# Performance work log

Measured on AMD Instinct MI355X. Metric: run time of the kernel, lower is better.

The kernel has to match this reference:

```python
import math
import jax, jax.numpy as jnp
from jax import lax
import numpy as np

D_MODEL = 1024
BATCH = 2
SEQ = 16384
DEPTH = 4

N_MEM = 256
EPS = 1e-5
N_EVEN = (DEPTH + 1) // 2
N_ODD = DEPTH // 2

SSD_HEADS = 16
SSD_HEAD_DIM = 64
SSD_INNER = SSD_HEADS * SSD_HEAD_DIM
SSD_GROUPS = 2
SSD_STATE = 64
SSD_CONV = 4
SSD_CHUNK = 128
SSD_XBC = SSD_INNER + 2 * SSD_GROUPS * SSD_STATE

GLA_HEADS = 4
GLA_KEY = D_MODEL // 2
GLA_VAL = D_MODEL
GLA_HK = GLA_KEY // GLA_HEADS
GLA_HV = GLA_VAL // GLA_HEADS
GLA_RANK = 16
GLA_TAU = 16.0
GLA_CHUNK = 64

IN_SPLITS = (SSD_INNER, SSD_XBC, SSD_HEADS, GLA_KEY, GLA_KEY, GLA_VAL, GLA_RANK, GLA_VAL)
IN_WIDTH = sum(IN_SPLITS)
MIX_WIDTH = SSD_INNER + GLA_VAL

DIFF_HEADS = 8
DIFF_HEAD_DIM = 64
DIFF_V_DIM = 2 * DIFF_HEAD_DIM
DIFF_QK = DIFF_HEADS * 2 * DIFF_HEAD_DIM
DIFF_QKV = 2 * DIFF_QK + DIFF_HEADS * DIFF_V_DIM
Q_BLOCK = 128

X_HEADS = 4
X_HEAD_DIM = D_MODEL // X_HEADS

D_FF = 4 * D_MODEL


def rmsnorm(x, w):
    xf = x.astype(jnp.float32)
    y = xf * lax.rsqrt(jnp.mean(xf * xf, axis=-1, keepdims=True) + EPS)
    return (y * w.astype(jnp.float32)).astype(x.dtype)


def causal_dwconv(x, w, b):
    k = w.shape[0]
    y = lax.conv_general_dilated(
        x, w[:, None, :].astype(x.dtype), window_strides=(1,), padding=[(k - 1, 0)],
        dimension_numbers=("NWC", "WIO", "NWC"), feature_group_count=x.shape[-1])
    return y + b.astype(x.dtype)


def to_chunks(t, size):
    b, l = t.shape[:2]
    return jnp.moveaxis(t.reshape(b, l // size, size, *t.shape[2:]), 1, 0)


def from_chunks(t):
    nc, b, q = t.shape[:3]
    return jnp.moveaxis(t, 0, 1).reshape(b, nc * q, *t.shape[3:])


def ssd_chunked(x, dt, a, bmat, cmat):
    f32 = jnp.float32
    b, l, h, p = x.shape
    g, n = bmat.shape[2:]
    e = h // g
    xdt = (x.astype(f32) * dt.astype(f32)[..., None]).reshape(b, l, g, e, p)
    loga = (dt.astype(f32) * a.astype(f32)).reshape(b, l, g, e)
    mask = jnp.tril(jnp.ones((SSD_CHUNK, SSD_CHUNK), dtype=bool))[None, :, :, None, None]

    def step(state, inp):
        xc, ac, bc, cc = inp
        cum = jnp.cumsum(ac, axis=1)
        seg = cum[:, :, None] - cum[:, None, :]
        decay = jnp.exp(jnp.where(mask, seg, -jnp.inf))
        scores = jnp.einsum("bqgn,bsgn->bqsg", cc, bc)
        y = jnp.einsum("bqsg,bqsge,bsgep->bqgep", scores, decay, xc)
        y = y + jnp.einsum("bqgn,bgepn->bqgep", cc, state) * jnp.exp(cum)[..., None]
        last = cum[:, -1]
        wts = jnp.exp(last[:, None] - cum)
        state = state * jnp.exp(last)[..., None, None] + jnp.einsum("bsge,bsgep,bsgn->bgepn", wts, xc, bc)
        return state, y

    state0 = jnp.zeros((b, g, e, p, n), f32)
    inputs = (to_chunks(xdt, SSD_CHUNK), to_chunks(loga, SSD_CHUNK),
              to_chunks(bmat.astype(f32), SSD_CHUNK), to_chunks(cmat.astype(f32), SSD_CHUNK))
    _, ys = lax.scan(step, state0, inputs)
    return from_chunks(ys).reshape(b, l, h, p).astype(x.dtype)


def gla_chunked(q, k, v, logg):
    f32 = jnp.float32
    b, l, h, dk = q.shape
    dv = v.shape[-1]
    mask = jnp.tril(jnp.ones((GLA_CHUNK, GLA_CHUNK), dtype=bool))[None, :, :, None, None]

    def step(s_state, inp):
        qc, kc, vc, gc = inp
        cum = jnp.cumsum(gc, axis=1)
        seg = cum[:, :, None] - cum[:, None, :]
        decay = jnp.exp(jnp.where(mask, seg, -jnp.inf))
        scores = jnp.einsum("bqhk,bshk,bqshk->bqsh", qc, kc, decay)
        o = jnp.einsum("bqsh,bshv->bqhv", scores, vc)
        o = o + jnp.einsum("bqhk,bhkv->bqhv", qc * jnp.exp(cum), s_state)
        last = cum[:, -1]
        s_state = s_state * jnp.exp(last)[..., None] + jnp.einsum(
            "bshk,bshv->bhkv", kc * jnp.exp(last[:, None] - cum), vc)
        return s_state, o

    s0 = jnp.zeros((b, h, dk, dv), f32)
    inputs = tuple(to_chunks(t.astype(f32), GLA_CHUNK) for t in (q, k, v, logg))
    _, os_ = lax.scan(step, s0, inputs)
    return from_chunks(os_).astype(v.dtype)


def ssd_gla_mixer(h, w_in, conv_w, conv_b, dt_bias, a_log, d_skip, ssd_norm, gla_w2, gla_b, gla_norm, w_out):
    b, l, _ = h.shape
    proj = h @ w_in
    z, xbc, dt, q, k, v, glr, r = jnp.split(proj, list(np.cumsum(IN_SPLITS)[:-1]), axis=-1)

    xbc = jax.nn.silu(causal_dwconv(xbc, conv_w, conv_b))
    xs, bm, cm = jnp.split(xbc, [SSD_INNER, SSD_INNER + SSD_GROUPS * SSD_STATE], axis=-1)
    xs = xs.reshape(b, l, SSD_HEADS, SSD_HEAD_DIM)
    bm = bm.reshape(b, l, SSD_GROUPS, SSD_STATE)
    cm = cm.reshape(b, l, SSD_GROUPS, SSD_STATE)
    dt = jax.nn.softplus((dt + dt_bias).astype(jnp.float32))
    a = -jnp.exp(a_log.astype(jnp.float32))
    y = ssd_chunked(xs, dt, a, bm, cm) + d_skip[:, None] * xs
    y = y.reshape(b, l, SSD_INNER) * jax.nn.silu(z)
    y = rmsnorm(y.reshape(b, l, SSD_GROUPS, SSD_INNER // SSD_GROUPS),
                ssd_norm.reshape(SSD_GROUPS, SSD_INNER // SSD_GROUPS)).reshape(b, l, SSD_INNER)

    q = q.reshape(b, l, GLA_HEADS, GLA_HK) * (GLA_HK ** -0.5)
    k = k.reshape(b, l, GLA_HEADS, GLA_HK)
    v = v.reshape(b, l, GLA_HEADS, GLA_HV)
    logg = jax.nn.log_sigmoid((glr @ gla_w2 + gla_b).astype(jnp.float32)) / GLA_TAU
    logg = logg.reshape(b, l, GLA_HEADS, GLA_HK)
    o = gla_chunked(q, k, v, logg)
    o = rmsnorm(o, gla_norm).reshape(b, l, GLA_VAL) * jax.nn.silu(r)

    return jnp.concatenate([y, o], axis=-1) @ w_out


def alibi_slopes(n):
    start = 2.0 ** (-8.0 / n)
    return np.array([start ** (i + 1) for i in range(n)], dtype=np.float32)


def diff_attention(h, w_qkv, lam_q1, lam_k1, lam_q2, lam_k2, subln, w_o, lambda_init):
    f32 = jnp.float32
    b, l, _ = h.shape
    qkv = h @ w_qkv
    q, k, v = jnp.split(qkv, [DIFF_QK, 2 * DIFF_QK], axis=-1)
    q = q.reshape(b, l, DIFF_HEADS, 2, DIFF_HEAD_DIM) * (DIFF_HEAD_DIM ** -0.5)
    k = k.reshape(b, l, DIFF_HEADS, 2, DIFF_HEAD_DIM)
    v = v.reshape(b, l, DIFF_HEADS, DIFF_V_DIM)
    lam = (jnp.exp(jnp.sum(lam_q1.astype(f32) * lam_k1.astype(f32)))
           - jnp.exp(jnp.sum(lam_q2.astype(f32) * lam_k2.astype(f32))) + lambda_init)
    slopes = jnp.asarray(alibi_slopes(DIFF_HEADS))[:, None, None]
    nb = l // Q_BLOCK
    qb = jnp.moveaxis(q.reshape(b, nb, Q_BLOCK, DIFF_HEADS, 2, DIFF_HEAD_DIM), 1, 0)
    kpos = jnp.arange(l)

    def block(args):
        qblk, i = args
        qpos = i * Q_BLOCK + jnp.arange(Q_BLOCK)
        dist = (qpos[:, None] - kpos[None, :]).astype(f32)
        bias = jnp.where(dist >= 0, -slopes * dist, -jnp.inf)
        s = jnp.einsum("bqhmd,bkhmd->bhmqk", qblk, k).astype(f32) + bias[None, :, None]
        p = jax.nn.softmax(s, axis=-1)
        attn = p[:, :, 0] - lam * p[:, :, 1]
        return jnp.einsum("bhqk,bkhv->bqhv", attn.astype(v.dtype), v)

    o = from_chunks(lax.map(block, (qb, jnp.arange(nb))))
    o = rmsnorm(o, subln) * (1.0 - lambda_init)
    return o.reshape(b, l, DIFF_HEADS * DIFF_V_DIM) @ w_o


def cross_attention(h, mem_n, wq, wkv, wo):
    b, l, _ = h.shape
    m = mem_n.shape[1]
    q = (h @ wq).reshape(b, l, X_HEADS, X_HEAD_DIM)
    k, v = jnp.split(mem_n @ wkv, 2, axis=-1)
    k = k.reshape(b, m, X_HEADS, X_HEAD_DIM)
    v = v.reshape(b, m, X_HEADS, X_HEAD_DIM)
    s = jnp.einsum("bqhd,bmhd->bhqm", q, k).astype(jnp.float32) * (X_HEAD_DIM ** -0.5)
    p = jax.nn.softmax(s, axis=-1)
    o = jnp.einsum("bhqm,bmhd->bqhd", p.astype(v.dtype), v)
    return o.reshape(b, l, D_MODEL) @ wo


def sq_relu_mlp(h, w1, w2):
    return jnp.square(jax.nn.relu(h @ w1)) @ w2


def setup_inputs(seed: int = 0) -> dict:
    key = jax.random.key(seed)
    ks = iter(jax.random.split(key, 40))

    def nrm(shape, scale):
        return jax.random.normal(next(ks), shape, jnp.float32) * scale

    def gain(shape):
        return 1.0 + nrm(shape, 0.02)

    x = nrm((BATCH, SEQ, D_MODEL), 1.0)
    mem = nrm((BATCH, N_MEM, D_MODEL), 1.0)
    ev_norm = gain((N_EVEN, D_MODEL))
    ev_w_in = nrm((N_EVEN, D_MODEL, IN_WIDTH), D_MODEL ** -0.5)
    ev_conv_w = nrm((N_EVEN, SSD_CONV, SSD_XBC), SSD_CONV ** -0.5)
    ev_conv_b = nrm((N_EVEN, SSD_XBC), 0.01)
    dt0 = jnp.exp(jax.random.uniform(next(ks), (N_EVEN, SSD_HEADS), jnp.float32,
                                     minval=math.log(1e-3), maxval=math.log(1e-1)))
    ev_dt_bias = dt0 + jnp.log(-jnp.expm1(-dt0))
    ev_a_log = jnp.log(jax.random.uniform(next(ks), (N_EVEN, SSD_HEADS), jnp.float32, minval=1.0, maxval=16.0))
    ev_d_skip = gain((N_EVEN, SSD_HEADS))
    ev_ssd_norm = gain((N_EVEN, SSD_INNER))
    ev_gla_w2 = nrm((N_EVEN, GLA_RANK, GLA_KEY), GLA_RANK ** -0.5)
    ev_gla_b = nrm((N_EVEN, GLA_KEY), 0.1)
    ev_gla_norm = gain((N_EVEN, GLA_HV))
    ev_w_out = nrm((N_EVEN, MIX_WIDTH, D_MODEL), MIX_WIDTH ** -0.5)
    od_norm = gain((N_ODD, D_MODEL))
    od_w_qkv = nrm((N_ODD, D_MODEL, DIFF_QKV), D_MODEL ** -0.5)
    od_lam_q1 = nrm((N_ODD, DIFF_HEAD_DIM), 0.1)
    od_lam_k1 = nrm((N_ODD, DIFF_HEAD_DIM), 0.1)
    od_lam_q2 = nrm((N_ODD, DIFF_HEAD_DIM), 0.1)
    od_lam_k2 = nrm((N_ODD, DIFF_HEAD_DIM), 0.1)
    od_subln = gain((N_ODD, DIFF_V_DIM))
    od_w_o = nrm((N_ODD, DIFF_HEADS * DIFF_V_DIM, D_MODEL), (DIFF_HEADS * DIFF_V_DIM) ** -0.5)
    xa_norm = gain((DEPTH, D_MODEL))
    xa_mem_norm = gain((DEPTH, D_MODEL))
    xa_wq = nrm((DEPTH, D_MODEL, D_MODEL), D_MODEL ** -0.5)
    xa_wkv = nrm((DEPTH, D_MODEL, 2 * D_MODEL), D_MODEL ** -0.5)
    xa_wo = nrm((DEPTH, D_MODEL, D_MODEL), D_MODEL ** -0.5)
    mlp_norm = gain((DEPTH, D_MODEL))
    mlp_w1 = nrm((DEPTH, D_MODEL, D_FF), D_MODEL ** -0.5)
# ... rest of the reference not shown
```

## Files before the change

### kernel.hip

```cpp
#include <hip/hip_runtime.h>
#include <hip/hip_cooperative_groups.h>
#include <cstdio>
#include <cstdint>
#include <cmath>
namespace cg = cooperative_groups;

namespace pg8 {
#define PG8_LAS __attribute__((address_space(3)))
typedef unsigned short bf16_t;
typedef short bf16x8 __attribute__((ext_vector_type(8)));
typedef float f32x4 __attribute__((ext_vector_type(4)));
typedef unsigned u32x4 __attribute__((ext_vector_type(4)));
constexpr int BM = 256, BK = 64, HALF = 128, HTB = HALF * BK * 2, STAGE_BYTES = 8 * HTB, NXCD = 8, WGM = 8;

__host__ __device__ __forceinline__ int lds_byte(int r, int c) { const int st = (r >> 4) * 2 + (c >> 5), rr = r & 15, cc = c & 31, ob = rr * 64 + cc * 2; return st * 1024 + (ob ^ (((ob >> 9) & 1) << 5)); }
__host__ __device__ __forceinline__ void stage_rc(int b, int& R, int& C) { const int st = b / 1024, sb = b % 1024, swz = sb ^ (((sb >> 9) & 1) << 5); R = (st >> 1) * 16 + swz / 64; C = (st & 1) * 32 + (swz % 64) / 2; }
__host__ __device__ __forceinline__ int perm32(int rho) { const int n = rho >> 4, i = rho & 15; return 8 * (i >> 2) + 4 * n + (i & 3); }

struct Unit { int pm, pn; };
struct Gemm { const bf16_t* A; const bf16_t* Bt; int M, N, K, lda, ldb; long a_pn, b_pn, b_b; int pm_per_b; };

struct StaticOrder {
    int nM, nN, nwg, G, c;
    __host__ __device__ void init(int M, int N, int G_, int c_) { nM = M / BM; nN = N / BM; nwg = nM * nN; G = G_; c = c_; }
    __host__ __device__ bool next(int i, Unit& u) const {
        const long L = (long)i * G + c; if (L >= nwg) return false;
        int wgid = (int)L; { const int q = nwg / NXCD, r = nwg % NXCD, xcd = wgid % NXCD, off = wgid / NXCD; wgid = (xcd < r ? xcd * (q + 1) : r * (q + 1) + (xcd - r) * q) + off; }
        const int nig = WGM * nN, gid = wgid / nig, fm = gid * WGM, gsz = (nM - fm) < WGM ? (nM - fm) : WGM;
        u.pm = fm + ((wgid % nig) % gsz); u.pn = (wgid % nig) / gsz; return true;
    }
    __device__ __forceinline__ void ptrs(const Unit& u, const Gemm& g, const char*& a, const char*& b) const {
        a = (const char*)(g.A + (size_t)u.pm * BM * g.lda + (size_t)u.pn * g.a_pn);
        b = (const char*)(g.Bt + (size_t)u.pn * g.b_pn + (size_t)(u.pm / g.pm_per_b) * g.b_b);
    }
    __device__ __forceinline__ void a_ready(const Unit&) const {}
    __device__ __forceinline__ void done(const Unit&) const {}
};

__device__ __forceinline__ unsigned cvt_pk_bf16(float lo, float hi) { unsigned r; asm volatile("v_cvt_pk_bf16_f32 %0, %1, %2" : "=v"(r) : "v"(lo), "v"(hi)); return r; }

__device__ __forceinline__ float rstd16(const float* p) {
    const f32x4 a = *(const f32x4*)p, b = *(const f32x4*)(p + 4), c = *(const f32x4*)(p + 8), d = *(const f32x4*)(p + 12);
    const float s = (((a[0] + a[1]) + (a[2] + a[3])) + ((b[0] + b[1]) + (b[2] + b[3]))) + (((c[0] + c[1]) + (c[2] + c[3])) + ((d[0] + d[1]) + (d[2] + d[3])));
    return rsqrtf(s * (1.f / 1024.f) + 1e-5f);
}
struct EpiU {
    static constexpr bool PERM = true, AFTER_DRAIN = false;
    int mode;
    bf16_t* O; int ldc; int act; int scale_cols; float scale;
    float* small_out; int small_pn;
    float* ssq; const float* nssq; int nmode;
    const float* base; const bf16_t* baseb; bf16_t* outb;
    __device__ __forceinline__ void operator()(const f32x4 (&acc)[2][2][4][2], const Unit& u, int wr, int wc, int fr, int fq) const {
        const int row0 = u.pm * BM + wr * 64 + fr; const int col0 = u.pn * BM + wc * 32 + 8 * fq;
        if (mode == 0) {
            if (small_out && u.pn == small_pn) {
                if (wc == 0) {
#pragma unroll
                    for (int ai = 0; ai < 2; ++ai)
#pragma unroll
                        for (int m = 0; m < 4; ++m) { const int rr = row0 + ai * HALF + m * 16; const float rsc = (nmode == 1) ? rstd16(nssq + (size_t)rr * 16) : 1.f;
                            float* p = small_out + (size_t)rr * 32 + 8 * fq; *(f32x4*)p = acc[ai][0][m][0] * rsc; *(f32x4*)(p + 4) = acc[ai][0][m][1] * rsc; }
                }
                return;
            }
            f32x4 csc[2][2];
#pragma unroll
            for (int bj = 0; bj < 2; ++bj)
#pragma unroll
                for (int e = 0; e < 4; ++e) { csc[bj][0][e] = (nmode == 2) ? rstd16(nssq + (size_t)(col0 + bj * HALF + e) * 16) : 1.f; csc[bj][1][e] = (nmode == 2) ? rstd16(nssq + (size_t)(col0 + bj * HALF + 4 + e) * 16) : 1.f; }
#pragma unroll
            for (int ai = 0; ai < 2; ++ai)
#pragma unroll
                for (int m = 0; m < 4; ++m) { bf16_t* rowp = O + (size_t)(row0 + ai * HALF + m * 16) * ldc + col0;
                    const float rsc = (nmode == 1) ? rstd16(nssq + (size_t)(row0 + ai * HALF + m * 16) * 16) : 1.f;
#pragma unroll
                    for (int bj = 0; bj < 2; ++bj) { f32x4 v0 = acc[ai][bj][m][0] * rsc * csc[bj][0], v1 = acc[ai][bj][m][1] * rsc * csc[bj][1];
                        if (act == 1) {
#pragma unroll
                            for (int e = 0; e < 4; ++e) { float t0 = fmaxf(v0[e], 0.f), t1 = fmaxf(v1[e], 0.f); v0[e] = t0 * t0; v1[e] = t1 * t1; } }
                        const float sc = (col0 + bj * HALF < scale_cols) ? scale : 1.f;
                        v0 = v0 * sc; v1 = v1 * sc; u32x4 w; w.x = cvt_pk_bf16(v0[0], v0[1]); w.y = cvt_pk_bf16(v0[2], v0[3]); w.z = cvt_pk_bf16(v1[0], v1[1]); w.w = cvt_pk_bf16(v1[2], v1[3]);
                        *(u32x4*)(rowp + bj * HALF) = w; } }
        } else {
#pragma unroll
            for (int ai = 0; ai < 2; ++ai)
#pragma unroll
                for (int m = 0; m < 4; ++m) { const size_t off = (size_t)(row0 + ai * HALF + m * 16) * ldc + col0; float ss = 0.f;
#pragma unroll
                    for (int bj = 0; bj < 2; ++bj) { f32x4 b0, b1;
                        if (baseb) { const u32x4 wv = *(const u32x4*)(baseb + off + bj * HALF);
                            b0 = (f32x4){__builtin_bit_cast(float, wv.x << 16), __builtin_bit_cast(float, wv.x & 0xffff0000u), __builtin_bit_cast(float, wv.y << 16), __builtin_bit_cast(float, wv.y & 0xffff0000u)};
                            b1 = (f32x4){__builtin_bit_cast(float, wv.z << 16), __builtin_bit_cast(float, wv.z & 0xffff0000u), __builtin_bit_cast(float, wv.w << 16), __builtin_bit_cast(float, wv.w & 0xffff0000u)}; }
                        else { const float* bp = base + off + bj * HALF; b0 = *(const f32x4*)bp; b1 = *(const f32x4*)(bp + 4); }
                        const f32x4 x0 = b0 + acc[ai][bj][m][0], x1 = b1 + acc[ai][bj][m][1];
                        u32x4 w; w.x = cvt_pk_bf16(x0[0], x0[1]); w.y = cvt_pk_bf16(x0[2], x0[3]); w.z = cvt_pk_bf16(x1[0], x1[1]); w.w = cvt_pk_bf16(x1[2], x1[3]);
                        *(u32x4*)(outb + off + bj * HALF) = w;
                        ss += (x0[0] * x0[0] + x0[1] * x0[1]) + (x0[2] * x0[2] + x0[3] * x0[3]) + (x1[0] * x1[0] + x1[1] * x1[1]) + (x1[2] * x1[2] + x1[3] * x1[3]); }
                    ss += __shfl_xor(ss, 16); ss += __shfl_xor(ss, 32);
                    if (fq == 0) ssq[(size_t)(row0 + ai * HALF + m * 16) * 16 + u.pn * 4 + wc] = ss;
                }
        }
    }
};

template <class Epi, class Sched, bool ALIGN_EPI = false, bool SP2 = false>
__device__ __forceinline__ void gemm_phase(PG8_LAS unsigned char* lds, const Gemm g, const Sched& S, const Epi& E, const int tid) {
    const int wid = __builtin_amdgcn_readfirstlane(tid >> 6), lane = tid & 63, wr = wid >> 2, wc = wid & 3, fr = lane & 15, fq = lane >> 4;
    const int K = g.K, nt = K / BK;
    unsigned voffA[2], voffB[2];
#pragma unroll
    for (int i = 0; i < 2; ++i) { int R, C; stage_rc(tid * 16 + i * 8192, R, C); const int Rb = Epi::PERM ? ((R & ~31) + perm32(R & 31)) : R;
        voffA[i] = (unsigned)(R * g.lda + C) * 2u; voffB[i] = (unsigned)(Rb * g.ldb + C) * 2u; }
    const size_t kstep = (size_t)(BK * 2);
    const size_t hstepA = (size_t)HALF * g.lda * 2, hstepB = (size_t)HALF * g.ldb * 2;
    const unsigned ldsw = (unsigned)wid * 1024u;
    const int aoff = lds_byte(wr * 64 + fr, fq * 8), boff = lds_byte(wc * 32 + fr, fq * 8);
#define PG8_SA(b, h) (((b) * 2 + (h)) * HTB)
#define PG8_SB(b, h) ((4 + (b) * 2 + (h)) * HTB)
#define PG8_STAGE(bufoff, gbase, voff) do { _Pragma("unroll") for (int _i = 0; _i < 2; ++_i) \
        __builtin_amdgcn_global_load_lds((const unsigned*)((const char*)(gbase) + (voff)[_i]), (PG8_LAS unsigned*)(lds + (bufoff) + ldsw + _i * 8192), 16, 0, 0); } while (0)
#define PG8_LDA(dst, b, h) do { _Pragma("unroll") for (int m = 0; m < 4; ++m) _Pragma("unroll") for (int k = 0; k < 2; ++k) dst[m][k] = *(const PG8_LAS bf16x8*)(lds + PG8_SA(b, h) + aoff + m * 2048 + k * 1024); } while (0)
#define PG8_LDB(dst, b, h) do { _Pragma("unroll") for (int n = 0; n < 2; ++n) _Pragma("unroll") for (int k = 0; k < 2; ++k) dst[n][k] = *(const PG8_LAS bf16x8*)(lds + PG8_SB(b, h) + boff + n * 2048 + k * 1024); } while (0)
#define PG8_MMA(ai, bj, At, Bt) do { __builtin_amdgcn_s_setprio(1); _Pragma("unroll") for (int m = 0; m < 4; ++m) _Pragma("unroll") for (int n = 0; n < 2; ++n) _Pragma("unroll") for (int k = 0; k < 2; ++k) \
        acc[ai][bj][m][n] = __builtin_amdgcn_mfma_f32_16x16x32_bf16(Bt[n][k], At[m][k], acc[ai][bj][m][n], 0, 0, 0); __builtin_amdgcn_s_setprio(0); } while (0)
#define PG8_WAIT_V(n) asm volatile("s_waitcnt vmcnt(" #n ")" ::: "memory")
#define PG8_WAIT_L(n) asm volatile("s_waitcnt lgkmcnt(" #n ")" ::: "memory")
#define PG8_BAR __builtin_amdgcn_s_barrier()
#define PG8_SCHED __builtin_amdgcn_sched_barrier(0)
    Unit cur, nxt; int ui = 0;
    if (!S.next(0, cur)) return;
    f32x4 acc[2][2][4][2];
#pragma unroll
    for (int a = 0; a < 2; ++a)
#pragma unroll
        for (int b = 0; b < 2; ++b)
#pragma unroll
            for (int m = 0; m < 4; ++m)
// ... 24 lines not shown
            const char* a2 = last ? nA : cA + (size_t)(t + 2) * kstep; const char* b2 = last ? nB : cB + (size_t)(t + 2) * kstep;
            const char* a3 = a2 + kstep; const char* b3 = b2 + kstep;
            if (last && has_next) S.a_ready(nxt);
            if constexpr (SP2) {
            PG8_LDB(B0, 0, 0); PG8_LDB(B1, 0, 1); PG8_SCHED; PG8_LDA(At, 0, 0); PG8_STAGE(PG8_SA(1, 1), a1 + hstepA, voffA);
            PG8_WAIT_V(8); PG8_WAIT_L(0); PG8_BAR; PG8_MMA(0, 0, At, B0); PG8_MMA(0, 1, At, B1); PG8_BAR; PG8_SCHED;
            PG8_LDA(At, 0, 1); PG8_STAGE(PG8_SB(0, 0), b2, voffB); PG8_STAGE(PG8_SB(0, 1), b2 + hstepB, voffB); PG8_STAGE(PG8_SA(0, 0), a2, voffA);
            PG8_WAIT_V(8); PG8_WAIT_L(0); PG8_BAR; PG8_MMA(1, 0, At, B0); PG8_MMA(1, 1, At, B1); PG8_BAR; PG8_SCHED;
            PG8_LDB(B0, 1, 0); PG8_LDB(B1, 1, 1); PG8_SCHED; PG8_LDA(At, 1, 0); PG8_STAGE(PG8_SA(0, 1), a2 + hstepA, voffA);
            PG8_WAIT_V(8); PG8_WAIT_L(0); PG8_BAR; PG8_MMA(0, 0, At, B0); PG8_MMA(0, 1, At, B1); PG8_BAR; PG8_SCHED;
            PG8_LDA(At, 1, 1); PG8_STAGE(PG8_SB(1, 0), b3, voffB); PG8_STAGE(PG8_SB(1, 1), b3 + hstepB, voffB); PG8_STAGE(PG8_SA(1, 0), a3, voffA);
            PG8_WAIT_V(8); PG8_WAIT_L(0); PG8_BAR; PG8_MMA(1, 0, At, B0); PG8_MMA(1, 1, At, B1); PG8_BAR; PG8_SCHED;
            } else {
            PG8_LDB(B0, 0, 0); PG8_SCHED; PG8_LDA(At, 0, 0); PG8_STAGE(PG8_SA(1, 1), a1 + hstepA, voffA);
            PG8_WAIT_L(8); PG8_BAR; PG8_WAIT_L(0); PG8_MMA(0, 0, At, B0); PG8_BAR; PG8_SCHED;
            PG8_LDB(B1, 0, 1); PG8_STAGE(PG8_SB(0, 0), b2, voffB);
            PG8_BAR; PG8_WAIT_L(0); PG8_MMA(0, 1, At, B1); PG8_BAR;
            PG8_LDA(At, 0, 1); PG8_STAGE(PG8_SA(0, 0), a2, voffA);
            PG8_BAR; PG8_WAIT_L(0); PG8_MMA(1, 0, At, B0); PG8_BAR; PG8_SCHED;
            PG8_STAGE(PG8_SB(0, 1), b2 + hstepB, voffB);
            PG8_WAIT_V(6); PG8_BAR; PG8_MMA(1, 1, At, B1); PG8_BAR;
            PG8_LDB(B0, 1, 0); PG8_SCHED; PG8_LDA(At, 1, 0); PG8_STAGE(PG8_SA(0, 1), a2 + hstepA, voffA);
            PG8_WAIT_L(8); PG8_BAR; PG8_WAIT_L(0); PG8_MMA(0, 0, At, B0); PG8_BAR; PG8_SCHED;
            PG8_LDB(B1, 1, 1); PG8_STAGE(PG8_SB(1, 0), b3, voffB);
            PG8_BAR; PG8_WAIT_L(0); PG8_MMA(0, 1, At, B1); PG8_BAR;
            PG8_LDA(At, 1, 1); PG8_STAGE(PG8_SA(1, 0), a3, voffA);
            PG8_BAR; PG8_WAIT_L(0); PG8_MMA(1, 0, At, B0); PG8_BAR; PG8_SCHED;
            PG8_STAGE(PG8_SB(1, 1), b3 + hstepB, voffB);
            PG8_WAIT_V(6); PG8_BAR; PG8_MMA(1, 1, At, B1); PG8_BAR;
            }
        }
        if constexpr (ALIGN_EPI) { if (wr == 0) PG8_BAR; }
        if constexpr (!Epi::AFTER_DRAIN) { E(acc, cur, wr, wc, fr, fq); S.done(cur); }
        if (!has_next) break;
#pragma unroll
        for (int a = 0; a < 2; ++a)
#pragma unroll
            for (int b = 0; b < 2; ++b)
#pragma unroll
                for (int m = 0; m < 4; ++m)
#pragma unroll
                    for (int n = 0; n < 2; ++n) acc[a][b][m][n] = (f32x4){0.f, 0.f, 0.f, 0.f};
        cur = nxt; cA = nA; cB = nB; ++ui;
        if constexpr (ALIGN_EPI) { if (wr == 1) PG8_BAR; }
    }
    PG8_WAIT_V(0);
    if constexpr (!ALIGN_EPI) { if (wr == 0) PG8_BAR; }
    PG8_BAR;
    if constexpr (Epi::AFTER_DRAIN) { E.fused(acc, cur, wr, wc, fr, fq, lds, wid, lane); S.done(cur); }
#undef PG8_SA
#undef PG8_SB
#undef PG8_STAGE
#undef PG8_LDA
#undef PG8_LDB
#undef PG8_MMA
#undef PG8_WAIT_V
#undef PG8_WAIT_L
#undef PG8_BAR
#undef PG8_SCHED
}
}

#define LAS __attribute__((address_space(3)))
#define DI __device__ __forceinline__
typedef unsigned short bf16;
typedef short bf16x8 __attribute__((ext_vector_type(8)));
typedef short s16x4 __attribute__((ext_vector_type(4)));
typedef float f32x4 __attribute__((ext_vector_type(4)));
typedef float f32x16 __attribute__((ext_vector_type(16)));
typedef unsigned u32x4 __attribute__((ext_vector_type(4)));
typedef unsigned u32x2 __attribute__((ext_vector_type(2)));
typedef LAS unsigned char* ldsp;

constexpr int T_ = 32768, L_ = 16384, D_ = 1024;
constexpr float EPS_ = 1e-5f;
constexpr size_t MiB = (size_t)1 << 20;
constexpr size_t WS_W = 1 * MiB;
constexpr size_t WS_WA = WS_W, WS_WV = WS_W + 9 * MiB, WS_WOUT = WS_W + 11 * MiB, WS_WQ = WS_W + 15 * MiB, WS_WKV = WS_W + 17 * MiB,
                 WS_WXO = WS_W + 21 * MiB, WS_W1 = WS_W + 23 * MiB, WS_W2 = WS_W + 31 * MiB;
constexpr size_t WS_XN = 40 * MiB, WS_KT = WS_XN, WS_DG = WS_XN + 33 * MiB;
constexpr size_t WS_BIG = 104 * MiB, WS_VT = 376 * MiB, WS_ORAW = 441 * MiB, WS_SMALL = 505 * MiB, WS_MEMN = 509 * MiB, WS_KX = 510 * MiB, WS_VXT = 511 * MiB, WS_END = 512 * MiB;
constexpr int PROJ_LD = 4352;
constexpr int PC_Z = 0, PC_XBC = 1024, PC_Q = 2304, PC_K = 2816, PC_R = 3328;
constexpr int LDS_BYTES = 136 * 1024;
constexpr int VT_LD = T_ + 64, KT_LD = T_ + 64, QK_LD = 2048 + 64;

DI unsigned f2bf(float f) { unsigned u = __builtin_bit_cast(unsigned, f); return (u + 0x7fffu + ((u >> 16) & 1u)) >> 16; }
typedef float f32x2_t __attribute__((ext_vector_type(2))); typedef __bf16 bf16x2_t __attribute__((ext_vector_type(2)));
DI unsigned pk2(float lo, float hi) { f32x2_t v = {lo, hi}; bf16x2_t b = __builtin_convertvector(v, bf16x2_t); return __builtin_bit_cast(unsigned, b); }
DI float bf2f(unsigned h) { return __builtin_bit_cast(float, h << 16); }
DI float bflo(unsigned w) { return __builtin_bit_cast(float, w << 16); }
DI float bfhi(unsigned w) { return __builtin_bit_cast(float, w & 0xffff0000u); }
DI float wave_sum(float v) {
#pragma unroll
    for (int o = 1; o < 64; o <<= 1) v += __shfl_xor(v, o);
    return v;
}
DI float wave_max(float v) {
#pragma unroll
    for (int o = 1; o < 64; o <<= 1) v = fmaxf(v, __shfl_xor(v, o));
    return v;
}
DI float siluf(float x) { return x * __builtin_amdgcn_rcpf(1.f + __builtin_amdgcn_exp2f(-1.4426950408889634f * x)); }
DI float softplusf(float x) {
    const float e = __expf(-fabsf(x));
    const float l = (e < 0.01f) ? e * (1.f - e * (0.5f - e * (1.f / 3.f))) : __logf(1.f + e);
    return fmaxf(x, 0.f) + l;
}
DI bf16x8 lds16(ldsp p, int off) { return *(LAS bf16x8*)(p + off); }
DI s16x4 lds8(ldsp p, int off) { return *(LAS s16x4*)(p + off); }
DI bf16x8 cat8(s16x4 a, s16x4 b) { return __builtin_shufflevector(a, b, 0, 1, 2, 3, 4, 5, 6, 7); }
DI f32x4 mfma16(bf16x8 a, bf16x8 b, f32x4 c) { return __builtin_amdgcn_mfma_f32_16x16x32_bf16(a, b, c, 0, 0, 0); }
DI f32x16 mfma32(bf16x8 a, bf16x8 b, f32x16 c) { return __builtin_amdgcn_mfma_f32_32x32x16_bf16(a, b, c, 0, 0, 0); }
DI int crow(int r, int hi) { return (r & 3) + 8 * (r >> 2) + 4 * hi; }
DI float max3f(float a, float b, float c) { float r; asm("v_max3_f32 %0, %1, %2, %3" : "=v"(r) : "v"(a), "v"(b), "v"(c)); return r; }
#define LDS_FENCE() asm volatile("s_waitcnt lgkmcnt(0)" ::: "memory")

DI void rms_rows_bf16(const float* x, const float* w, bf16* out, int nrows, int gw, int NGW, int lane) {
    for (int m = 2 * gw; m < nrows; m += 2 * NGW) {
        const f32x4* xr0 = (const f32x4*)(x + (size_t)m * D_) + lane; const f32x4* xr1 = xr0 + D_ / 4;
        f32x4 v0[4], v1[4]; float s0 = 0.f, s1 = 0.f;
#pragma unroll
        for (int j = 0; j < 4; ++j) { v0[j] = xr0[64 * j]; v1[j] = xr1[64 * j]; }
#pragma unroll
        for (int j = 0; j < 4; ++j) { s0 += (v0[j].x * v0[j].x + v0[j].y * v0[j].y) + (v0[j].z * v0[j].z + v0[j].w * v0[j].w); s1 += (v1[j].x * v1[j].x + v1[j].y * v1[j].y) + (v1[j].z * v1[j].z + v1[j].w * v1[j].w); }
#pragma unroll
        for (int o = 1; o < 64; o <<= 1) { s0 += __shfl_xor(s0, o); s1 += __shfl_xor(s1, o); }
        const float r0 = rsqrtf(s0 * (1.f / D_) + EPS_), r1 = rsqrtf(s1 * (1.f / D_) + EPS_);
        u32x2* o0 = (u32x2*)(out + (size_t)m * D_) + lane; u32x2* o1 = o0 + D_ / 4;
#pragma unroll
        for (int j = 0; j < 4; ++j) { const f32x4 wv = ((const f32x4*)w)[lane + 64 * j];
            u32x2 a, b; a.x = pk2(v0[j].x * r0 * wv.x, v0[j].y * r0 * wv.y); a.y = pk2(v0[j].z * r0 * wv.z, v0[j].w * r0 * wv.w);
            b.x = pk2(v1[j].x * r1 * wv.x, v1[j].y * r1 * wv.y); b.y = pk2(v1[j].z * r1 * wv.z, v1[j].w * r1 * wv.w);
            o0[64 * j] = a; o1[64 * j] = b; }
    }
}
template <bool TO_F32> DI void rms_rows_from_bf16(const bf16* x, const float* w, bf16* outb, float* outf, int nrows, int gw, int NGW, int lane) {
    f32x4 wv[4];
#pragma unroll
    for (int j = 0; j < 4; ++j) wv[j] = ((const f32x4*)(w + lane * 16))[j];
    for (int m = 2 * gw; m < nrows; m += 2 * NGW) {
        u32x4 ra[2], rb[2];
#pragma unroll
        for (int u = 0; u < 2; ++u) { const u32x4* p = (const u32x4*)(x + (size_t)(m + u) * D_ + lane * 16); ra[u] = p[0]; rb[u] = p[1]; }
#pragma unroll
        for (int u = 0; u < 2; ++u) {
            float v[16];
            v[0] = bflo(ra[u].x); v[1] = bfhi(ra[u].x); v[2] = bflo(ra[u].y); v[3] = bfhi(ra[u].y); v[4] = bflo(ra[u].z); v[5] = bfhi(ra[u].z); v[6] = bflo(ra[u].w); v[7] = bfhi(ra[u].w);
            v[8] = bflo(rb[u].x); v[9] = bfhi(rb[u].x); v[10] = bflo(rb[u].y); v[11] = bfhi(rb[u].y); v[12] = bflo(rb[u].z); v[13] = bfhi(rb[u].z); v[14] = bflo(rb[u].w); v[15] = bfhi(rb[u].w);
            float s = 0.f;
#pragma unroll
            for (int i = 0; i < 16; ++i) s += v[i] * v[i];
            const float r = rsqrtf(wave_sum(s) * (1.f / D_) + EPS_);
#pragma unroll
            for (int i = 0; i < 16; ++i) v[i] = v[i] * r * wv[i >> 2][i & 3];
            if (TO_F32) { f32x4* o = (f32x4*)(outf + (size_t)(m + u) * D_ + lane * 16);
#pragma unroll
                for (int j = 0; j < 4; ++j) o[j] = (f32x4){v[4 * j], v[4 * j + 1], v[4 * j + 2], v[4 * j + 3]}; }
            else { u32x4 a, b; a.x = pk2(v[0], v[1]); a.y = pk2(v[2], v[3]); a.z = pk2(v[4], v[5]); a.w = pk2(v[6], v[7]); b.x = pk2(v[8], v[9]); b.y = pk2(v[10], v[11]); b.z = pk2(v[12], v[13]); b.w = pk2(v[14], v[15]);
                u32x4* o = (u32x4*)(outb + (size_t)(m + u) * D_ + lane * 16); o[0] = a; o[1] = b; }
        }
    }
}
DI void xb_rows(const float* x, bf16* out, float* ssq, int nrows, int gw, int NGW, int lane) {
    for (int m = gw; m < nrows; m += NGW) {
        const f32x4* xr = (const f32x4*)(x + (size_t)m * D_) + lane;
        f32x4 v[4]; float s = 0.f;
// ... 583 lines not shown
            const float inv = 1.f / wave_sum((v0 + v1) + (v2 + v3));
            u32x2 o; o.x = pk2(v0 * inv, v1 * inv); o.y = pk2(v2 * inv, v3 * inv);
            *((u32x2*)(S + (size_t)(r0 + i) * 256) + lane) = o;
        }
    }
}

#define GAS __attribute__((address_space(1)))
#define XB_TMO      128
#define XB_XCNT(j)  (256  + 64 * (j))
#define XB_XSUB(j)  (1280 + 64 * (j))
#define XB_XGEN(j)  (2304 + 64 * (j))
#define XB_TOP      3328
#define XB_TOPGEN   3392
#define XCD_BAR_WORDS 3456
#define XB_SPIN_CAP (1u << 18)

__device__ __forceinline__ unsigned xb_ld(unsigned* p)              { return __hip_atomic_load(p, __ATOMIC_RELAXED, __HIP_MEMORY_SCOPE_AGENT); }
__device__ __forceinline__ unsigned xb_add(unsigned* p, unsigned v) { return __hip_atomic_fetch_add(p, v, __ATOMIC_RELAXED, __HIP_MEMORY_SCOPE_AGENT); }
__device__ __forceinline__ unsigned xb_xcc_id() { return (unsigned)__builtin_amdgcn_s_getreg((3 << 11) | 20) & 0xFu; }
#define XB_SPIN(cond, bar) do { unsigned _sp = 0; while (cond) { __builtin_amdgcn_s_sleep(1); \
    if ((++_sp & 255u) == 0u) { if (xb_ld(&(bar)[XB_TMO])) break; if (_sp > XB_SPIN_CAP) { atomicAdd(&(bar)[XB_TMO], 1u); break; } } } } while (0)

struct XcdBarrier {
    unsigned* bar; unsigned x;
    volatile LAS unsigned* st;
};

__device__ __forceinline__ XcdBarrier xcd_barrier_post(unsigned* bar, volatile LAS unsigned* st) {
    XcdBarrier b; b.bar = bar; b.x = xb_xcc_id(); b.st = st;
    if (threadIdx.x == 0) (void)xb_add(&bar[XB_XCNT(b.x)], 1u);
    return b;
}
__device__ __forceinline__ void xcd_barrier_complete(unsigned* bar, unsigned x, unsigned& nloc, unsigned& nx) {
    const unsigned G = gridDim.x * gridDim.y * gridDim.z;
    unsigned sum, cnt, mine, sp = 0u;
    for (;;) {
        sum = 0u; cnt = 0u; mine = 0u;
#pragma unroll
        for (unsigned j = 0; j < 16; ++j) { const unsigned c = xb_ld(&bar[XB_XCNT(j)]); sum += c; cnt += (c > 0u) ? 1u : 0u; mine = (j == x) ? c : mine; }
        if (sum == G) break;
        __builtin_amdgcn_s_sleep(1);
        if ((++sp & 255u) == 0u) { if (xb_ld(&bar[XB_TMO])) break; if (sp > XB_SPIN_CAP) { atomicAdd(&bar[XB_TMO], 1u); break; } }
    }
    nloc = mine > 0u ? mine : 1u; nx = cnt > 0u ? cnt : 1u;
}

__device__ __forceinline__ void xcd_barrier(const XcdBarrier& b) {
    asm volatile("s_waitcnt vmcnt(0)" ::: "memory");
    __syncthreads();
    if (threadIdx.x == 0) {
        unsigned* bar = b.bar;
        __builtin_amdgcn_s_waitcnt(0);
        unsigned nloc = b.st[0], nx = b.st[1];
        if (nloc == 0u) { xcd_barrier_complete(bar, b.x, nloc, nx); b.st[0] = nloc; b.st[1] = nx; }
        const unsigned old = xb_add(&bar[XB_XSUB(b.x)], 1u);
        const unsigned gen = old / nloc;
        if (old + 1u == (gen + 1u) * nloc) {
            __builtin_amdgcn_fence(__ATOMIC_RELEASE, "agent");
            asm volatile("s_waitcnt vmcnt(0)" ::: "memory");
            const unsigned og = xb_add(&bar[XB_TOP], 1u);
            const unsigned tg = og / nx;
            if (og + 1u == (tg + 1u) * nx) xb_add(&bar[XB_TOPGEN], 1u);
            else XB_SPIN(xb_ld(&bar[XB_TOPGEN]) == tg, bar);
            __builtin_amdgcn_fence(__ATOMIC_ACQUIRE, "agent");
            xb_add(&bar[XB_XGEN(b.x)], 1u);
            asm volatile("s_waitcnt vmcnt(0)" ::: "memory");
        } else {
            XB_SPIN(xb_ld(&bar[XB_XGEN(b.x)]) == gen, bar);
            __builtin_amdgcn_fence(__ATOMIC_ACQUIRE, "agent");
            asm volatile("s_waitcnt vmcnt(0)" ::: "memory");
        }
    }
    __syncthreads();
}

struct Args { const float* in[31]; float* out; unsigned char* ws; float lam_init[2]; int ph_lo, ph_hi; };
constexpr int NPL = 15, NPH = 4 * NPL + 1;

DI pg8::Gemm mk_gemm(const bf16* A, const bf16* Bt, int M, int N, int K, int lda, int ldb) {
    pg8::Gemm g; g.A = A; g.Bt = Bt; g.M = M; g.N = N; g.K = K; g.lda = lda; g.ldb = ldb; g.a_pn = 0; g.b_pn = (long)256 * ldb; g.b_b = 0; g.pm_per_b = 1 << 30; return g;
}
DI pg8::EpiU mk_store(bf16* O, int ldc, int act, int scale_cols, float scale) {
    pg8::EpiU e; e.mode = 0; e.O = O; e.ldc = ldc; e.act = act; e.scale_cols = scale_cols; e.scale = scale; e.small_out = nullptr; e.small_pn = -1; e.base = nullptr; e.baseb = nullptr; e.outb = nullptr; e.ssq = nullptr; e.nssq = nullptr; e.nmode = 0; return e;
}
DI pg8::EpiU mk_res(const float* base, const bf16* baseb, bf16* outb, float* ssq) {
    pg8::EpiU e; e.mode = 1; e.ssq = ssq; e.nssq = nullptr; e.nmode = 0; e.O = nullptr; e.ldc = D_; e.act = 0; e.scale_cols = 0; e.scale = 1.f; e.small_out = nullptr; e.small_pn = -1; e.base = base; e.baseb = baseb; e.outb = outb; return e;
}

__global__ void __launch_bounds__(512, 2) mega_fwd(Args a) {
    extern __shared__ __attribute__((aligned(16))) unsigned char lds_raw[];
    ldsp lds = (ldsp)lds_raw;
    cg::grid_group grid = cg::this_grid();
    volatile LAS unsigned* bst = (volatile LAS unsigned*)(lds + LDS_BYTES - 16);
    if (threadIdx.x < 4) bst[threadIdx.x] = 0u;
    __syncthreads();
    const XcdBarrier xbar = xcd_barrier_post((unsigned*)(a.ws + 4096), bst);
    const int G = gridDim.x, blk = blockIdx.x, NGW = G * 8;
    for (int ph = a.ph_lo; ph < a.ph_hi; ++ph) {
#define PHASE_IDS int tid = threadIdx.x; asm volatile("" : "+v"(tid)); const int lane = tid & 63, wave = __builtin_amdgcn_readfirstlane(tid >> 6), gw = blk * 8 + wave; (void)lane; (void)gw; (void)wave;
        unsigned char* ws = a.ws;
        bf16* XN = (bf16*)(ws + WS_XN); bf16* BIG = (bf16*)(ws + WS_BIG); bf16* VT = (bf16*)(ws + WS_VT); bf16* ORAW = (bf16*)a.out;   bf16* XR = (bf16*)(ws + WS_ORAW);
        float* SSQ_M = (float*)a.out; float* SSQ_X = (float*)(ws + WS_SMALL); float* SSQ_F = (float*)(ws + WS_SMALL + 2 * MiB);
        float* SMALL = (float*)(ws + WS_SMALL); bf16* MEMN = (bf16*)(ws + WS_MEMN); bf16* KX = (bf16*)(ws + WS_KX); bf16* VXT = (bf16*)(ws + WS_VXT);
        bf16* KT = (bf16*)(ws + WS_KT); float* DG = (float*)(ws + WS_DG); bf16* TAIL = (bf16*)(ws + WS_DG + 1 * MiB);
        bf16* WA = (bf16*)(ws + WS_WA); bf16* WV = (bf16*)(ws + WS_WV); bf16* WOUT = (bf16*)(ws + WS_WOUT); bf16* WQ = (bf16*)(ws + WS_WQ); bf16* WKV = (bf16*)(ws + WS_WKV);
        bf16* WXO = (bf16*)(ws + WS_WXO); bf16* W1 = (bf16*)(ws + WS_W1); bf16* W2 = (bf16*)(ws + WS_W2);
        bf16* QX = BIG; bf16* SP = BIG + (size_t)T_ * 1024; bf16* OX = BIG + (size_t)2 * T_ * 1024;
        bf16* OATT = (bf16*)(ws + WS_BIG + 132 * MiB);

        const int layer = ph / NPL, k = ph % NPL;
        const bool even = !(layer & 1); const int li = layer >> 1;
        bool did = true; int nj = 0;
        const bool x_in = (layer == 0 && k <= 5);
        if (ph == NPH - 1) { PHASE_IDS
            rms_rows_from_bf16<true>(XR, a.in[30], nullptr, a.out, T_, gw, NGW, lane);
        } else if (k == 0) { PHASE_IDS
            LAS float* scr = (LAS float*)(lds + wave * 16384);
            const float* wq = a.in[24] + (size_t)layer * 1024 * 1024; const float* wkv = a.in[25] + (size_t)layer * 1024 * 2048; const float* wxo = a.in[26] + (size_t)layer * 1024 * 1024;
            const float* w1 = a.in[28] + (size_t)layer * 1024 * 4096; const float* w2 = a.in[29] + (size_t)layer * 4096 * 1024;
            const int I_Q = 16 * 32, I_KV = 16 * 64, I_XO = 16 * 32, I_1 = 16 * 128, I_2 = 64 * 32;
            const int I_A = even ? 16 * 144 : 16 * 64, I_V = 16 * 32, I_O = even ? 32 * 32 : 16 * 32;
            const int NIT = I_Q + I_KV + I_XO + I_1 + I_2 + I_A + I_V + I_O;
            for (int it = gw; it < NIT; it += NGW) {
                int r = it;
                if (r < I_Q) { conv_item(wq, 1024, 1024, WQ, 1024, 0, 0, scr, r, lane, a.in[22] + (size_t)layer * 1024); continue; } r -= I_Q;
                if (r < I_KV) { conv_item(wkv, 2048, 1024, WKV, 2048, 0, 0, scr, r, lane); continue; } r -= I_KV;
                if (r < I_XO) { conv_item(wxo, 1024, 1024, WXO, 1024, 0, 0, scr, r, lane); continue; } r -= I_XO;
                if (r < I_1) { conv_item(w1, 4096, 1024, W1, 4096, 0, 0, scr, r, lane, a.in[27] + (size_t)layer * 1024); continue; } r -= I_1;
                if (r < I_2) { conv_item(w2, 1024, 4096, W2, 1024, 0, 0, scr, r, lane); continue; } r -= I_2;
                if (even) {
                    const float* win = a.in[3] + (size_t)li * 1024 * 5408; const float* wout = a.in[13] + (size_t)li * 2048 * 1024;
                    if (r < I_A) { conv_item(win, 5408, 1024, WA, 4608, 1, 0, scr, r, lane, a.in[2] + (size_t)li * 1024); continue; } r -= I_A;
                    if (r < I_V) { conv_item(win, 5408, 1024, WV, 1024, 0, 3344, scr, r, lane, a.in[2] + (size_t)li * 1024); continue; } r -= I_V;
                    conv_item(wout, 1024, 2048, WOUT, 1024, 0, 0, scr, r, lane);
                } else {
                    const float* wqkv = a.in[15] + (size_t)li * 1024 * 3072; const float* wo = a.in[21] + (size_t)li * 1024 * 1024;
                    if (r < I_A) { conv_item(wqkv, 3072, 1024, WA, 2048, 0, 0, scr, r, lane, a.in[14] + (size_t)li * 1024); continue; } r -= I_A;
                    if (r < I_V) { conv_item(wqkv, 3072, 1024, WV, 1024, 0, 2048, scr, r, lane, a.in[14] + (size_t)li * 1024); continue; } r -= I_V;
                    conv_item(wo, 1024, 1024, WOUT, 1024, 0, 0, scr, r, lane);
                }
            }
            if (layer == 0) xb_rows(a.in[0], XR, SSQ_M, T_, gw, NGW, lane);
            rms_rows_bf16(a.in[1], a.in[23] + (size_t)layer * 1024, MEMN, 512, gw, NGW, lane);
            if (blk == 0 && tid < 64) ((float*)ws)[tid] = 0.f;
        } else if (k == 1) { nj = 4;
        } else if (k == 2) { PHASE_IDS
            if (even) { for (int u = blk; u < T_ / 128; u += G) prep_unit(u, BIG, SMALL, KT, DG, TAIL, a.in[10] + (size_t)li * 16 * 512, a.in[11] + (size_t)li * 512, a.in[6] + li * 16, a.in[7] + li * 16, a.in[4] + (size_t)li * 4 * 1280, a.in[5] + (size_t)li * 1280, lds, tid); }
            else {
                qk_norms(BIG, (float*)ws, gw, NGW, lane);
                xcd_barrier(xbar);
                {
                    const int x = blk & 7, j = blk >> 3, bb = (x >> 1) & 1, br = x & 1, grp = x >> 2;
#pragma unroll 1
                    for (int u = 0; u < 8; ++u) { const int s = u >> 1; const int head = grp ? (s == 0 ? 6 : s == 1 ? 4 : s == 2 ? 3 : 2) : (s == 0 ? 7 : s == 1 ? 5 : s == 2 ? 1 : 0);
                        attn_unit(bb, 2 * head + br, (u & 1) ? j : 63 - j, BIG, VT, OATT, (const float*)ws, lds, tid); }
                }
            }
        } else if (k == 3) { PHASE_IDS
            if (even) {
                for (int j = blk; j < 64; j += G) {
                    if (j < 32) ssd_chain(j >> 4, j & 15, BIG, SMALL, TAIL, a.in[8] + li * 16, lds, tid);
                    else { const int i2 = j - 32; gla_chain(i2 >> 4, (i2 >> 2) & 3, i2 & 3, BIG, KT, VT, DG, ORAW, lds, tid); }
                }
            } else combine_rows(OATT, XN, a.in[16] + li * 64, a.in[17] + li * 64, a.in[18] + li * 64, a.in[19] + li * 64, a.in[20] + li * 128, a.lam_init[li], gw, NGW, lane);
        } else if (k == 4) { PHASE_IDS
            if (even) gate_rows(BIG, ORAW, a.in[9] + (size_t)li * 1024, a.in[12] + (size_t)li * 256, gw, NGW, lane);
            else nj = 1;
        } else if (k == 5) { if (even) nj = 1; else did = false;
        } else if (k == 6) { did = false;
        } else if (k == 9) { PHASE_IDS softmax_rows256(SP, T_ * 4, gw, NGW, lane);
        } else if (k == 12) { did = false;
        } else nj = 1;
        for (int j = 0; j < nj; ++j) { PHASE_IDS
            pg8::Gemm g = mk_gemm(XN, WA, T_, 1024, 1024, 1024, 1024); pg8::EpiU e = mk_store(BIG, 1024, 0, 0, 1.f);
            if (k == 1) {
                if (j == 0) { if (even) { g = mk_gemm(XR, WA, T_, 4608, 1024, 1024, 1024); e = mk_store(BIG, PROJ_LD, 0, 0, 1.f); e.small_out = SMALL; e.small_pn = 17; }
                              else { g = mk_gemm(XR, WA, T_, 2048, 1024, 1024, 1024); e = mk_store(BIG, QK_LD, 0, 1024, 0.125f * 1.4426950408889634f); }
                              e.nssq = SSQ_M; e.nmode = 1; }
                else if (j == 1) { g = mk_gemm(WV, XR, 1024, T_, 1024, 1024, 1024); e = mk_store(VT, VT_LD, 0, 0, 1.f); e.nssq = SSQ_M; e.nmode = 2; }
                else if (j == 2) { g = mk_gemm(MEMN, WKV, 512, 1024, 1024, 1024, 1024); e = mk_store(KX, 1024, 0, 0, 1.f); }
                else { g = mk_gemm(WKV + (size_t)1024 * 1024, MEMN, 1024, 512, 1024, 1024, 1024); e = mk_store(VXT, 512, 0, 0, 1.f); }
            } else if (k == 4) { g = mk_gemm(XN, WOUT, T_, 1024, 1024, 1024, 1024); e = mk_res(nullptr, XR, XR, SSQ_X);
            } else if (k == 5) {
                g = mk_gemm(ORAW, WOUT, T_, 1024, 2048, 2048, 2048); e = mk_res(nullptr, XR, XR, SSQ_X);
            } else if (k == 7) { g = mk_gemm(XR, WQ, T_, 1024, 1024, 1024, 1024); e = mk_store(QX, 1024, 0, 1024, 0.0625f); e.nssq = SSQ_X; e.nmode = 1;
            } else if (k == 8) { g = mk_gemm(QX, KX, T_, 1024, 256, 1024, 1024); g.a_pn = 256; g.b_pn = 256; g.b_b = (long)256 * 1024; g.pm_per_b = 64; e = mk_store(SP, 1024, 0, 0, 1.f);
            } else if (k == 10) { g = mk_gemm(SP, VXT, T_, 1024, 256, 1024, 512); g.a_pn = 256; g.b_pn = (long)256 * 512; g.b_b = 256; g.pm_per_b = 64; e = mk_store(OX, 1024, 0, 0, 1.f);
            } else if (k == 11) { g = mk_gemm(OX, WXO, T_, 1024, 1024, 1024, 1024); e = mk_res(nullptr, XR, XR, SSQ_F);
            } else if (k == 13) { g = mk_gemm(XR, W1, T_, 4096, 1024, 1024, 1024); e = mk_store(BIG, 4096, 1, 0, 1.f); e.nssq = SSQ_F; e.nmode = 1;
            } else if (k == 14) { g = mk_gemm(BIG, W2, T_, 1024, 4096, 4096, 4096); e = mk_res(nullptr, XR, XR, SSQ_M); }
            pg8::StaticOrder S; S.init(g.M, g.N, G, (blk + 64 * j * (j >= 2)) % G);
            pg8::gemm_phase<pg8::EpiU, pg8::StaticOrder, true, true>(lds, g, S, e, tid);
        }
        if (did && ph + 1 < a.ph_hi) { if (ph == 0) grid.sync(); else xcd_barrier(xbar); }
    }
}

extern "C" void kernel_launch(void* const* d_in, const int* in_sizes, int n_in, void* d_out, int out_size, void* d_ws, size_t ws_size, hipStream_t stream) {
    static int grid = 0;
    if (grid == 0) {
        if (n_in != 31 || out_size != T_ * D_ || ws_size < WS_END) { fprintf(stderr, "kernel_launch: unexpected problem (n_in %d out %d ws %zu)\n", n_in, out_size, ws_size); grid = -1; return; }
        int dev = 0, cus = 0, per_cu = 0;
        hipGetDevice(&dev); hipDeviceGetAttribute(&cus, hipDeviceAttributeMultiprocessorCount, dev);
        if (hipFuncSetAttribute((const void*)mega_fwd, hipFuncAttributeMaxDynamicSharedMemorySize, LDS_BYTES) != hipSuccess) { fprintf(stderr, "kernel_launch: hipFuncSetAttribute failed\n"); grid = -1; return; }
        if (hipOccupancyMaxActiveBlocksPerMultiprocessor(&per_cu, (const void*)mega_fwd, 512, LDS_BYTES) != hipSuccess || per_cu < 1) { fprintf(stderr, "kernel_launch: occupancy query says %d\n", per_cu); per_cu = 1; }
        (void)hipGetLastError();
        grid = cus;
        if (grid != 256) { fprintf(stderr, "kernel_launch: built for a 256-CU device (got %d)\n", cus); grid = -1; return; }
    }
    if (grid < 0) return;
    Args a{};
    for (int i = 0; i < 31; ++i) a.in[i] = (const float*)d_in[i];
    a.out = (float*)d_out; a.ws = (unsigned char*)d_ws;
    a.lam_init[0] = (float)(0.8 - 0.6 * exp(-0.3 * 1.0)); a.lam_init[1] = (float)(0.8 - 0.6 * exp(-0.3 * 3.0));
    a.ph_lo = 0; a.ph_hi = NPH;
#ifdef PROBE_PREFIX
    {
        Args p = a; p.ph_hi = PROBE_PREFIX; void* pargs[] = {&p};
        (void)hipMemsetAsync(d_ws, 0, 65536, stream);
        (void)hipLaunchCooperativeKernel((const void*)mega_fwd, dim3(grid), dim3(512), pargs, LDS_BYTES, stream);
    }
#endif
    if (hipMemsetAsync(d_ws, 0, 65536, stream) != hipSuccess) { fprintf(stderr, "kernel_launch: memset failed\n"); return; }
    void* args[] = {&a};
    hipError_t e = hipLaunchCooperativeKernel((const void*)mega_fwd, dim3(grid), dim3(512), args, LDS_BYTES, stream);
    if (e != hipSuccess) fprintf(stderr, "cooperative launch failed: %s (grid %d)\n", hipGetErrorString(e), grid);
}
```

Before: 9.345 ms.

## Fuse cross-attention softmax into the QK score GEMM epilogue

The cross-attention score GEMM now computes the full 256-wide row softmax inside its epilogue. Row max and row sum are reduced across waves through a small LDS scratch area placed after the GEMM stages, and normalized bf16 probabilities are stored directly. The separate softmax phase and its barrier are dropped, which removes a read and write pass over the score matrix. The cost is two extra workgroup barriers per tile and a slightly larger LDS allocation, which may affect occupancy.

```diff
diff --git a/kernel.hip b/kernel.hip
--- a/kernel.hip
+++ b/kernel.hip
@@ -49,11 +49,56 @@
     int mode;
     bf16_t* O; int ldc; int act; int scale_cols; float scale;
     float* small_out; int small_pn;
+    PG8_LAS float* smx;
     float* ssq; const float* nssq; int nmode;
     const float* base; const bf16_t* baseb; bf16_t* outb;
     __device__ __forceinline__ void operator()(const f32x4 (&acc)[2][2][4][2], const Unit& u, int wr, int wc, int fr, int fq) const {
         const int row0 = u.pm * BM + wr * 64 + fr; const int col0 = u.pn * BM + wc * 32 + 8 * fq;
         if (mode == 0) {
+            if (smx) {
+#pragma unroll
+                for (int ai = 0; ai < 2; ++ai)
+#pragma unroll
+                    for (int m = 0; m < 4; ++m) { float mx = -INFINITY;
+#pragma unroll
+                        for (int bj = 0; bj < 2; ++bj)
+#pragma unroll
+                            for (int n = 0; n < 2; ++n)
+#pragma unroll
+                                for (int e = 0; e < 4; ++e) mx = fmaxf(mx, acc[ai][bj][m][n][e]);
+                        mx = fmaxf(mx, __shfl_xor(mx, 16)); mx = fmaxf(mx, __shfl_xor(mx, 32));
+                        if (fq == 0) smx[(ai * HALF + wr * 64 + m * 16 + fr) * 4 + wc] = mx; }
+                asm volatile("s_waitcnt lgkmcnt(0)\n\ts_barrier" ::: "memory");
+#pragma unroll
+                for (int ai = 0; ai < 2; ++ai)
+#pragma unroll
+                    for (int m = 0; m < 4; ++m) { const int rl = ai * HALF + wr * 64 + m * 16 + fr;
+                        const f32x4 q4 = *(PG8_LAS f32x4*)(smx + rl * 4); const float mx = fmaxf(fmaxf(q4[0], q4[1]), fmaxf(q4[2], q4[3]));
+                        float sm = 0.f;
+#pragma unroll
+                        for (int bj = 0; bj < 2; ++bj)
+#pragma unroll
+                            for (int n = 0; n < 2; ++n)
+#pragma unroll
+                                for (int e = 0; e < 4; ++e) sm += __expf(acc[ai][bj][m][n][e] - mx);
+                        sm += __shfl_xor(sm, 16); sm += __shfl_xor(sm, 32);
+                        if (fq == 0) smx[1024 + rl * 4 + wc] = sm; }
+                asm volatile("s_waitcnt lgkmcnt(0)\n\ts_barrier" ::: "memory");
+#pragma unroll
+                for (int ai = 0; ai < 2; ++ai)
+#pragma unroll
+                    for (int m = 0; m < 4; ++m) { const int rl = ai * HALF + wr * 64 + m * 16 + fr;
+                        const f32x4 q4 = *(PG8_LAS f32x4*)(smx + rl * 4); const float mx = fmaxf(fmaxf(q4[0], q4[1]), fmaxf(q4[2], q4[3]));
+                        const f32x4 l4 = *(PG8_LAS f32x4*)(smx + 1024 + rl * 4); const float inv = 1.f / ((l4[0] + l4[1]) + (l4[2] + l4[3]));
+                        bf16_t* rowp = O + (size_t)(row0 + ai * HALF + m * 16) * ldc + col0;
+#pragma unroll
+                        for (int bj = 0; bj < 2; ++bj) { f32x4 v0, v1;
+#pragma unroll
+                            for (int e = 0; e < 4; ++e) { v0[e] = __expf(acc[ai][bj][m][0][e] - mx) * inv; v1[e] = __expf(acc[ai][bj][m][1][e] - mx) * inv; }
+                            u32x4 w; w.x = cvt_pk_bf16(v0[0], v0[1]); w.y = cvt_pk_bf16(v0[2], v0[3]); w.z = cvt_pk_bf16(v1[0], v1[1]); w.w = cvt_pk_bf16(v1[2], v1[3]);
+                            *(u32x4*)(rowp + bj * HALF) = w; } }
+                return;
+            }
             if (small_out && u.pn == small_pn) {
                 if (wc == 0) {
 #pragma unroll
@@ -244,7 +289,7 @@
 constexpr size_t WS_BIG = 104 * MiB, WS_VT = 376 * MiB, WS_ORAW = 441 * MiB, WS_SMALL = 505 * MiB, WS_MEMN = 509 * MiB, WS_KX = 510 * MiB, WS_VXT = 511 * MiB, WS_END = 512 * MiB;
 constexpr int PROJ_LD = 4352;
 constexpr int PC_Z = 0, PC_XBC = 1024, PC_Q = 2304, PC_K = 2816, PC_R = 3328;
-constexpr int LDS_BYTES = 136 * 1024;
+constexpr int LDS_BYTES = 140 * 1024;
 constexpr int VT_LD = T_ + 64, KT_LD = T_ + 64, QK_LD = 2048 + 64;
 
 DI unsigned f2bf(float f) { unsigned u = __builtin_bit_cast(unsigned, f); return (u + 0x7fffu + ((u >> 16) & 1u)) >> 16; }
@@ -994,10 +1039,10 @@
     pg8::Gemm g; g.A = A; g.Bt = Bt; g.M = M; g.N = N; g.K = K; g.lda = lda; g.ldb = ldb; g.a_pn = 0; g.b_pn = (long)256 * ldb; g.b_b = 0; g.pm_per_b = 1 << 30; return g;
 }
 DI pg8::EpiU mk_store(bf16* O, int ldc, int act, int scale_cols, float scale) {
-    pg8::EpiU e; e.mode = 0; e.O = O; e.ldc = ldc; e.act = act; e.scale_cols = scale_cols; e.scale = scale; e.small_out = nullptr; e.small_pn = -1; e.base = nullptr; e.baseb = nullptr; e.outb = nullptr; e.ssq = nullptr; e.nssq = nullptr; e.nmode = 0; return e;
+    pg8::EpiU e; e.mode = 0; e.O = O; e.ldc = ldc; e.act = act; e.scale_cols = scale_cols; e.scale = scale; e.small_out = nullptr; e.small_pn = -1; e.base = nullptr; e.baseb = nullptr; e.outb = nullptr; e.ssq = nullptr; e.nssq = nullptr; e.nmode = 0; e.smx = nullptr; return e;
 }
 DI pg8::EpiU mk_res(const float* base, const bf16* baseb, bf16* outb, float* ssq) {
-    pg8::EpiU e; e.mode = 1; e.ssq = ssq; e.nssq = nullptr; e.nmode = 0; e.O = nullptr; e.ldc = D_; e.act = 0; e.scale_cols = 0; e.scale = 1.f; e.small_out = nullptr; e.small_pn = -1; e.base = base; e.baseb = baseb; e.outb = outb; return e;
+    pg8::EpiU e; e.mode = 1; e.ssq = ssq; e.nssq = nullptr; e.nmode = 0; e.smx = nullptr; e.O = nullptr; e.ldc = D_; e.act = 0; e.scale_cols = 0; e.scale = 1.f; e.small_out = nullptr; e.small_pn = -1; e.base = base; e.baseb = baseb; e.outb = outb; return e;
 }
 
 __global__ void __launch_bounds__(512, 2) mega_fwd(Args a) {
@@ -1081,7 +1126,7 @@
             else nj = 1;
         } else if (k == 5) { if (even) nj = 1; else did = false;
         } else if (k == 6) { did = false;
-        } else if (k == 9) { PHASE_IDS softmax_rows256(SP, T_ * 4, gw, NGW, lane);
+        } else if (k == 9) { did = false;
         } else if (k == 12) { did = false;
         } else nj = 1;
         for (int j = 0; j < nj; ++j) { PHASE_IDS
@@ -1097,7 +1142,7 @@
             } else if (k == 5) {
                 g = mk_gemm(ORAW, WOUT, T_, 1024, 2048, 2048, 2048); e = mk_res(nullptr, XR, XR, SSQ_X);
             } else if (k == 7) { g = mk_gemm(XR, WQ, T_, 1024, 1024, 1024, 1024); e = mk_store(QX, 1024, 0, 1024, 0.0625f); e.nssq = SSQ_X; e.nmode = 1;
-            } else if (k == 8) { g = mk_gemm(QX, KX, T_, 1024, 256, 1024, 1024); g.a_pn = 256; g.b_pn = 256; g.b_b = (long)256 * 1024; g.pm_per_b = 64; e = mk_store(SP, 1024, 0, 0, 1.f);
+            } else if (k == 8) { g = mk_gemm(QX, KX, T_, 1024, 256, 1024, 1024); g.a_pn = 256; g.b_pn = 256; g.b_b = (long)256 * 1024; g.pm_per_b = 64; e = mk_store(SP, 1024, 0, 0, 1.f); e.smx = (PG8_LAS float*)(lds + 131072);
             } else if (k == 10) { g = mk_gemm(SP, VXT, T_, 1024, 256, 1024, 512); g.a_pn = 256; g.b_pn = (long)256 * 512; g.b_b = 256; g.pm_per_b = 64; e = mk_store(OX, 1024, 0, 0, 1.f);
             } else if (k == 11) { g = mk_gemm(OX, WXO, T_, 1024, 1024, 1024, 1024); e = mk_res(nullptr, XR, XR, SSQ_F);
             } else if (k == 13) { g = mk_gemm(XR, W1, T_, 4096, 1024, 1024, 1024); e = mk_store(BIG, 4096, 1, 0, 1.f); e.nssq = SSQ_F; e.nmode = 1;
```

New measurement: 9.226 ms. About the same (-1.3%).
